# Kernel optimization log

Measured on AMD Instinct MI355X. Metric: run time of the kernel, lower is better.

Reference implementation:

```python
import math
import jax, jax.numpy as jnp
from jax import lax
import numpy as np

D_MODEL = 2048
BATCH = 4
SEQ = 4096
DEPTH = 2

CTX_LEN = 256
GRID_W = 64
NORM_EPS = 1e-6

HY_WIDTH = D_MODEL
HY_EMB = 33
HY_BANDS = (HY_EMB - 1) // 2
HY_FILTER_HIDDEN = 64
HY_FAST_DECAY_PCT = 0.3
HY_SLOW_DECAY_PCT = 1.5
HY_DECAY_TARGET = 1e-2

RET_HEADS = 8
RET_QK_DIM = D_MODEL // RET_HEADS
RET_V_DIM = 2 * D_MODEL // RET_HEADS
RET_QK_WIDTH = RET_HEADS * RET_QK_DIM
RET_V_WIDTH = RET_HEADS * RET_V_DIM
RET_CHUNK = 128
ROPE_BASE = 10000.0

SPLIT_SIZES = (RET_QK_WIDTH, RET_QK_WIDTH, RET_V_WIDTH, RET_V_WIDTH, 3 * HY_WIDTH, HY_WIDTH, 2 * D_MODEL)
IN_WIDTH = sum(SPLIT_SIZES)
ADA_WIDTH = 3 * D_MODEL


def rmsnorm(x, g):
    xf = x.astype(jnp.float32)
    y = xf * lax.rsqrt(jnp.mean(xf * xf, axis=-1, keepdims=True) + NORM_EPS)
    return (y * g.astype(jnp.float32)).astype(x.dtype)


def ada_modulation(cond, ada_w, ada_b):
    mod = jax.nn.silu(cond) @ ada_w + ada_b
    return jnp.split(mod, 3, axis=-1)


def short_conv(u, w, b):
    L = u.shape[1]
    up = jnp.pad(u, ((0, 0), (1, 1), (0, 0)))
    return up[:, 0:L] * w[0] + up[:, 1:L + 1] * w[1] + up[:, 2:L + 2] * w[2] + b


def hyena_filters(L, w1, b1, w2, b2, w3, b3, freq, w_out):
    t = jnp.linspace(0.0, 1.0, L, dtype=jnp.float32)[:, None]
    ang = 2.0 * math.pi * jnp.arange(L, dtype=jnp.float32)[:, None] / L
    f = jnp.linspace(1e-4, HY_BANDS - 1, HY_BANDS, dtype=jnp.float32)[None, :]
    z = jnp.concatenate([t, jnp.cos(f * ang), -jnp.sin(f * ang)], axis=-1).astype(w1.dtype)
    h = jnp.sin(freq * (z @ w1 + b1))
    h = jnp.sin(freq * (h @ w2 + b2))
    h = jnp.sin(freq * (h @ w3 + b3))
    h = (h @ w_out).astype(jnp.float32)
    max_decay = math.log(HY_DECAY_TARGET) / HY_FAST_DECAY_PCT
    min_decay = math.log(HY_DECAY_TARGET) / HY_SLOW_DECAY_PCT
    deltas = jnp.abs(jnp.linspace(min_decay, max_decay, HY_WIDTH, dtype=jnp.float32))
    window = jnp.exp(-t * deltas[None, :])
    return h[:, :HY_WIDTH] * window, h[:, HY_WIDTH:] * window


def fft_long_conv(u, hf, hb):
    L, C = hf.shape
    k = jnp.concatenate([hf, jnp.zeros((1, C), jnp.float32), hb[1:][::-1]], axis=0)
    kf = jnp.fft.rfft(k, n=2 * L, axis=0)
    uf = jnp.fft.rfft(u.astype(jnp.float32), n=2 * L, axis=1)
    y = jnp.fft.irfft(uf * kf[None], n=2 * L, axis=1)[:, :L]
    return y.astype(u.dtype)


def to_heads(u, d):
    B, L, _ = u.shape
    return u.reshape(B, L, RET_HEADS, d).transpose(0, 2, 1, 3).astype(jnp.float32)


def rotary_2d(u, row, col):
    dh = u.shape[-1]
    half, quarter = dh // 2, dh // 4
    inv = 1.0 / (ROPE_BASE ** (jnp.arange(quarter, dtype=jnp.float32) / quarter))

    def rot(part, pos):
        a = pos[:, None] * inv[None, :]
        cos, sin = jnp.cos(a), jnp.sin(a)
        p1, p2 = part[..., :quarter], part[..., quarter:]
        return jnp.concatenate([p1 * cos - p2 * sin, p1 * sin + p2 * cos], axis=-1)

    return jnp.concatenate([rot(u[..., :half], row), rot(u[..., half:], col)], axis=-1)


def retention_scan(q, k, v, log_gamma, s0):
    B, H, L, _ = q.shape
    dv = v.shape[-1]
    n = L // RET_CHUNK

    def chunks(u):
        return u.reshape(B, H, n, RET_CHUNK, u.shape[-1]).transpose(2, 0, 1, 3, 4)

    idx = jnp.arange(RET_CHUNK, dtype=jnp.float32)
    lg = log_gamma.astype(jnp.float32)[:, None]
    diff = idx[:, None] - idx[None, :]
    inner_decay = jnp.where(diff >= 0, jnp.exp(lg[:, :, None] * jnp.maximum(diff, 0.0)), 0.0)
    q_decay = jnp.exp(lg * (idx + 1.0))[:, :, None]
    k_decay = jnp.exp(lg * (RET_CHUNK - 1.0 - idx))[:, :, None]
    chunk_decay = jnp.exp(lg * RET_CHUNK)[:, :, None]

    def step(s, blk):
        qi, ki, vi = blk
        scores = jnp.einsum('bhqd,bhkd->bhqk', qi, ki) * inner_decay
        o = jnp.einsum('bhqk,bhkv->bhqv', scores, vi) + jnp.einsum('bhqd,bhdv->bhqv', qi * q_decay, s)
        s = s * chunk_decay + jnp.einsum('bhkd,bhkv->bhdv', ki * k_decay, vi)
        return s, o

    s, o = lax.scan(step, s0, (chunks(q), chunks(k), chunks(v)))
    return o.transpose(1, 2, 0, 3, 4).reshape(B, H, L, dv), s


def head_rmsnorm(o):
    return o * lax.rsqrt(jnp.mean(o * o, axis=-1, keepdims=True) + NORM_EPS)


def mixer(h, rope_pos, s0_f, s0_b, w_in, conv_w, conv_b, f_w1, f_b1, f_w2, f_b2, f_w3, f_b3,
          f_freq, f_wout, hy_bias, log_decay, w_hy_out, w_ret_out, w_o):
    B, L, _ = h.shape
    points = np.cumsum(SPLIT_SIZES)[:-1].tolist()
    q, k, v, ret_gate, hy_in, hy_gate, merge_gate = jnp.split(h @ w_in, points, axis=-1)

    hf, hb = hyena_filters(L, f_w1, f_b1, f_w2, f_b2, f_w3, f_b3, f_freq, f_wout)
    hv, hx0, hx1 = jnp.split(short_conv(hy_in, conv_w, conv_b), 3, axis=-1)
    hv = hv * hx1
    hv = fft_long_conv(hv, hf, hb) + hy_bias * hv
    hy_y = hv * hx0

    q = to_heads(q, RET_QK_DIM)
    k = to_heads(k, RET_QK_DIM) * (RET_QK_DIM ** -0.5)
    v = to_heads(v, RET_V_DIM)
    if rope_pos is not None:
        q = rotary_2d(q, rope_pos[0], rope_pos[1])
        k = rotary_2d(k, rope_pos[0], rope_pos[1])
    o_f, s_f = retention_scan(q, k, v, log_decay[0], s0_f)
    o_b, s_b = retention_scan(jnp.flip(q, 2), jnp.flip(k, 2), jnp.flip(v, 2), log_decay[1], s0_b)
    o = head_rmsnorm(o_f + jnp.flip(o_b, 2))
    ret_y = o.transpose(0, 2, 1, 3).reshape(B, L, RET_V_WIDTH).astype(h.dtype)

    g_hy, g_ret = jnp.split(merge_gate, 2, axis=-1)
    hy_out = (hy_y * jax.nn.silu(hy_gate)) @ w_hy_out
    ret_out = (ret_y * jax.nn.silu(ret_gate)) @ w_ret_out
    out = (jax.nn.sigmoid(g_hy) * hy_out + jax.nn.sigmoid(g_ret) * ret_out) @ w_o
    return out, s_f, s_b


def context_states(h_ctx, w_in, log_decay):
    kv = h_ctx @ w_in[:, RET_QK_WIDTH:2 * RET_QK_WIDTH + RET_V_WIDTH]
    k, v = jnp.split(kv, [RET_QK_WIDTH], axis=-1)
    k = to_heads(k, RET_QK_DIM) * (RET_QK_DIM ** -0.5)
    v = to_heads(v, RET_V_DIM)
    L = k.shape[2]
    pos = jnp.arange(L, dtype=jnp.float32)
    w_f = jnp.exp(log_decay[0][:, None] * (L - 1.0 - pos))
    w_b = jnp.exp(log_decay[1][:, None] * pos)
    s_f = jnp.einsum('bhld,hl,bhlv->bhdv', k, w_f, v)
    s_b = jnp.einsum('bhld,hl,bhlv->bhdv', k, w_b, v)
    return s_f, s_b


def setup_inputs(seed: int = 0) -> dict:
    key = jax.random.key(seed)
    ks = jax.random.split(key, 24)
    f32 = jnp.float32

    def nrm(k, shape, s):
        return jax.random.normal(k, shape, f32) * s

    base_decay = np.log(-np.log(1.0 - 2.0 ** (-5.0 - np.arange(RET_HEADS)))).astype(np.float32)
    return {
        "x": nrm(ks[0], (BATCH, SEQ, D_MODEL), 1.0),
        "c": nrm(ks[1], (BATCH, D_MODEL), 1.0),
        "ctx": nrm(ks[2], (BATCH, CTX_LEN, D_MODEL), 1.0),
        "c_ctx": nrm(ks[3], (D_MODEL,), 1.0),
        "ln_g": 1.0 + nrm(ks[4], (DEPTH, D_MODEL), 0.02),
        "ada_w": nrm(ks[5], (DEPTH, D_MODEL, ADA_WIDTH), 0.5 * D_MODEL ** -0.5),
        "ada_b": nrm(ks[6], (DEPTH, ADA_WIDTH), 0.02),
        "w_in": nrm(ks[7], (DEPTH, D_MODEL, IN_WIDTH), D_MODEL ** -0.5),
        "hy_conv_w": nrm(ks[8], (DEPTH, 3, 3 * HY_WIDTH), 3.0 ** -0.5),
        "hy_conv_b": nrm(ks[9], (DEPTH, 3 * HY_WIDTH), 0.02),
        "hy_filt_w1": nrm(ks[10], (DEPTH, HY_EMB, HY_FILTER_HIDDEN), HY_EMB ** -0.5),
        "hy_filt_b1": nrm(ks[11], (DEPTH, HY_FILTER_HIDDEN), 0.02),
        "hy_filt_w2": nrm(ks[12], (DEPTH, HY_FILTER_HIDDEN, HY_FILTER_HIDDEN), HY_FILTER_HIDDEN ** -0.5),
        "hy_filt_b2": nrm(ks[13], (DEPTH, HY_FILTER_HIDDEN), 0.02),
        "hy_filt_w3": nrm(ks[14], (DEPTH, HY_FILTER_HIDDEN, HY_FILTER_HIDDEN), HY_FILTER_HIDDEN ** -0.5),
        "hy_filt_b3": nrm(ks[15], (DEPTH, HY_FILTER_HIDDEN), 0.02),
        "hy_filt_freq": 1.0 + nrm(ks[16], (DEPTH, HY_FILTER_HIDDEN), 0.02),
        "hy_filt_wout": nrm(ks[17], (DEPTH, HY_FILTER_HIDDEN, 2 * HY_WIDTH), 0.2 * HY_FILTER_HIDDEN ** -0.5),
        "hy_bias": nrm(ks[18], (DEPTH, HY_WIDTH), 0.1),
        "ret_decay": jnp.asarray(base_decay)[None, None, :] + nrm(ks[19], (DEPTH, 2, RET_HEADS), 0.01),
        "w_hy_out": nrm(ks[20], (DEPTH, HY_WIDTH, D_MODEL), HY_WIDTH ** -0.5),
        "w_ret_out": nrm(ks[21], (DEPTH, RET_V_WIDTH, D_MODEL), RET_V_WIDTH ** -0.5),
        "w_o": nrm(ks[22], (DEPTH, D_MODEL, D_MODEL), D_MODEL ** -0.5),
        "final_g": 1.0 + nrm(ks[23], (D_MODEL,), 0.02),
    }


def reference(x, c, ctx, c_ctx, ln_g, ada_w, ada_b, w_in, hy_conv_w, hy_conv_b, hy_filt_w1,
              hy_filt_b1, hy_filt_w2, hy_filt_b2, hy_filt_w3, hy_filt_b3, hy_filt_freq,
              hy_filt_wout, hy_bias, ret_decay, w_hy_out, w_ret_out, w_o, final_g):
    B, L, _ = x.shape
    rows = L // GRID_W
    row = jnp.repeat(jnp.arange(rows, dtype=jnp.float32), GRID_W)
    col = jnp.tile(jnp.arange(GRID_W, dtype=jnp.float32), rows)
    zero_state = jnp.zeros((B, RET_HEADS, RET_QK_DIM, RET_V_DIM), jnp.float32)

    for i in range(DEPTH):
        log_decay = -jnp.exp(ret_decay[i].astype(jnp.float32))
        mixer_params = (w_in[i], hy_conv_w[i], hy_conv_b[i], hy_filt_w1[i], hy_filt_b1[i],
                        hy_filt_w2[i], hy_filt_b2[i], hy_filt_w3[i], hy_filt_b3[i],
                        hy_filt_freq[i], hy_filt_wout[i], hy_bias[i], log_decay,
                        w_hy_out[i], w_ret_out[i], w_o[i])

        sh_c, sc_c, g_c = ada_modulation(c_ctx[None, None, :], ada_w[i], ada_b[i])
        h_ctx = rmsnorm(ctx, ln_g[i]) * (1.0 + sc_c) + sh_c
        if i < DEPTH - 1:
            out_c, s_ctx_f, s_ctx_b = mixer(h_ctx, None, zero_state, zero_state, *mixer_params)
            ctx_next = ctx + g_c * out_c
        else:
            s_ctx_f, s_ctx_b = context_states(h_ctx, w_in[i], log_decay)
            ctx_next = ctx

        sh, sc, g = ada_modulation(c[:, None, :], ada_w[i], ada_b[i])
        h = rmsnorm(x, ln_g[i]) * (1.0 + sc) + sh
        out, _, _ = mixer(h, (row, col), s_ctx_f, s_ctx_b, *mixer_params)
        x = x + g * out
        ctx = ctx_next

    return rmsnorm(x, final_g)
```

## Files before the change

### kernel.hip

```cpp
#include <hip/hip_runtime.h>
#include <hip/hip_cooperative_groups.h>
#include <cstdio>
namespace cg = cooperative_groups;

typedef unsigned short bf16_t;
typedef short bf16x8 __attribute__((ext_vector_type(8)));
typedef float f32x4 __attribute__((ext_vector_type(4)));
typedef float f32x16 __attribute__((ext_vector_type(16)));
typedef unsigned u32x4 __attribute__((ext_vector_type(4)));
typedef unsigned u32x2 __attribute__((ext_vector_type(2)));
#define DI __device__ __forceinline__

DI int otid(int wid) { int t; asm volatile("v_mbcnt_lo_u32_b32 %0, -1, 0\n\tv_mbcnt_hi_u32_b32 %0, -1, %0" : "=v"(t)); return wid * 64 + t; }
DI float wsum(float v, int lane) {
#pragma unroll
  for (int o = 32; o > 0; o >>= 1) v += __int_as_float(__builtin_amdgcn_ds_bpermute((lane ^ o) << 2, __float_as_int(v)));
  return v; }
DI float bf2f(bf16_t u) { return __uint_as_float(((unsigned)u) << 16); }
typedef __bf16 bf16v2 __attribute__((ext_vector_type(2)));
typedef float f32v2 __attribute__((ext_vector_type(2)));
DI unsigned pk2(float lo, float hi) { f32v2 v = {lo, hi}; bf16v2 b = __builtin_convertvector(v, bf16v2); return __builtin_bit_cast(unsigned, b); }
DI bf16_t f2bf(float f) { return (bf16_t)(pk2(f, 0.f) & 0xffffu); }
DI float lo2f(unsigned u) { return __uint_as_float(u << 16); }
DI float hi2f(unsigned u) { return __uint_as_float(u & 0xffff0000u); }
DI float sigmoidf_(float v) { return 1.f / (1.f + __expf(-v)); }
DI float siluf_(float v) { return v / (1.f + __expf(-v)); }
// ... 263 lines not shown
  for (int q = 0; q < 4; ++q)
#pragma unroll
    for (int rr = 0; rr < 2; ++rr) { const int k = (tid >> 4) + 32 * rr, n = (tid & 15) * 4; float* t = tile + q * 4160 + k * 65 + n; const float4 x = v[q * 2 + rr]; t[0] = x.x; t[1] = x.y; t[2] = x.z; t[3] = x.w; }
  __syncthreads();
#pragma unroll
  for (int q = 0; q < 4; ++q) { const int n = tid >> 3, k8 = (tid & 7) * 8; const float* t = tile + q * 4160; u32x4 o;
#pragma unroll
    for (int e = 0; e < 4; ++e) o[e] = pk2(t[(k8 + 2 * e) * 65 + n] * scale, t[(k8 + 2 * e + 1) * 65 + n] * scale);
    *(u32x4*)(Wt + (size_t)(n0 + n) * K + k0 + q * 64 + k8) = o; }
  __syncthreads();
}
__device__ void phase_cvt(const Params& p, int l, unsigned char* shm) {
  float* tile = (float*)shm;
  for (int it = blockIdx.x; it < 4096; it += gridDim.x) {
    if (it < 3072) { const int kg = it & 7, n0 = (it >> 3) * 64;
      cvt_group(p.wid, p.w_in + (size_t)l * DM * INW, (bf16_t*)(p.ws + OFF_WTIN), DM, INW, kg * 256, n0, (n0 >= 2048 && n0 < 4096) ? 0.0625f : 1.f, tile); }
    else if (it < 3328) { const int e = it - 3072; cvt_group(p.wid, p.w_hy_out + (size_t)l * DM * DM, (bf16_t*)(p.ws + OFF_WTHY), DM, DM, (e & 7) * 256, (e >> 3) * 64, 1.f, tile); }
    else if (it < 3840) { const int e = it - 3328; cvt_group(p.wid, p.w_ret_out + (size_t)l * 4096 * DM, (bf16_t*)(p.ws + OFF_WTRET), 4096, DM, (e & 15) * 256, (e >> 4) * 64, 1.f, tile); }
    else { const int e = it - 3840; cvt_group(p.wid, p.w_o + (size_t)l * DM * DM, (bf16_t*)(p.ws + OFF_WTO), DM, DM, (e & 7) * 256, (e >> 3) * 64, 1.f, tile); }
  }
}

__device__ void filt_item(const Params& p, int l, int Ls, int T, bool isctx, unsigned char* shm) {
  float* z = (float*)shm; float* ha = z + 33 * 36; float* hb = ha + 33 * 64;
  const int tid = otid(p.wid);
  const float* w1 = p.fw1 + l * 33 * 64; const float* b1 = p.fb1 + l * 64; const float* w2 = p.fw2 + l * 4096; const float* b2 = p.fb2 + l * 64;
  const float* w3 = p.fw3 + l * 4096; const float* b3 = p.fb3 + l * 64; const float* fq = p.ffreq + l * 64; const float* wout = p.fwout + (size_t)l * 64 * 4096;
  for (int i = tid; i < 33 * 33; i += 512) { const int pl = i / 33, f = i % 33; int pp = T * 32 + pl; if (pp > Ls - 1) pp = Ls - 1;
    float val;
    if (f == 0) val = (float)pp / (float)(Ls - 1);
    else { const int j = (f - 1) & 15; const float fj = 1e-4f + (float)j * ((15.f - 1e-4f) / 15.f); const float ang = 6.283185307179586f * (float)pp / (float)Ls; const float a = fj * ang; val = (f <= 16) ? cosf(a) : -sinf(a); }
    z[pl * 36 + f] = val; }
  __syncthreads();
  for (int idx = tid; idx < 33 * 16; idx += 512) { const int pl = idx >> 4, j0 = (idx & 15) * 4; float a[4] = {0.f, 0.f, 0.f, 0.f};
#pragma unroll 3
    for (int k = 0; k < 33; ++k) { const float v = z[pl * 36 + k]; const float4 w = *(const float4*)(w1 + k * 64 + j0); a[0] += v * w.x; a[1] += v * w.y; a[2] += v * w.z; a[3] += v * w.w; }
#pragma unroll
    for (int e = 0; e < 4; ++e) ha[pl * 64 + j0 + e] = sinf(fq[j0 + e] * (a[e] + b1[j0 + e])); }
  __syncthreads();
  for (int idx = tid; idx < 33 * 16; idx += 512) { const int pl = idx >> 4, j0 = (idx & 15) * 4; float a[4] = {0.f, 0.f, 0.f, 0.f};
#pragma unroll 4
    for (int k = 0; k < 64; ++k) { const float v = ha[pl * 64 + k]; const float4 w = *(const float4*)(w2 + k * 64 + j0); a[0] += v * w.x; a[1] += v * w.y; a[2] += v * w.z; a[3] += v * w.w; }
#pragma unroll
    for (int e = 0; e < 4; ++e) hb[pl * 64 + j0 + e] = sinf(fq[j0 + e] * (a[e] + b2[j0 + e])); }
  __syncthreads();
  for (int idx = tid; idx < 33 * 16; idx += 512) { const int pl = idx >> 4, j0 = (idx & 15) * 4; float a[4] = {0.f, 0.f, 0.f, 0.f};
#pragma unroll 4
    for (int k = 0; k < 64; ++k) { const float v = hb[pl * 64 + k]; const float4 w = *(const float4*)(w3 + k * 64 + j0); a[0] += v * w.x; a[1] += v * w.y; a[2] += v * w.z; a[3] += v * w.w; }
#pragma unroll
    for (int e = 0; e < 4; ++e) ha[pl * 64 + j0 + e] = sinf(fq[j0 + e] * (a[e] + b3[j0 + e])); }
  __syncthreads();
  const int c2 = tid * 8; const bool isb = c2 >= 2048; const int cb = c2 & 2047;
  const float mind = logf(0.01f) / 1.5f, maxd = logf(0.01f) / 0.3f;
  bf16_t* G = (bf16_t*)(p.ws + OFF_G + (size_t)l * G_LAYER); float* GC = (float*)(p.ws + OFF_GC);
  for (int pgh = 0; pgh < 8; ++pgh) {
    const int pg = pgh >> 1, c4 = c2 + (pgh & 1) * 4;
    const int plb = pg * 8 + (isb ? 0 : 1);
    float acc[8][4];
#pragma unroll
    for (int e = 0; e < 8; ++e) { acc[e][0] = 0.f; acc[e][1] = 0.f; acc[e][2] = 0.f; acc[e][3] = 0.f; }
#pragma unroll 8
    for (int k = 0; k < 64; ++k) { const float4 wa = *(const float4*)(wout + k * 4096 + c4);
#pragma unroll
      for (int e = 0; e < 8; ++e) { const float h = ha[(plb + e) * 64 + k]; acc[e][0] += h * wa.x; acc[e][1] += h * wa.y; acc[e][2] += h * wa.z; acc[e][3] += h * wa.w; } }
    const int pp0 = T * 32 + plb;
#pragma unroll
    for (int cc = 0; cc < 4; ++cc) { const int c = (c4 & 2047) + cc; const float delta = fabsf(mind + (float)c * ((maxd - mind) / 2047.f));
      float v[8];
#pragma unroll
      for (int e = 0; e < 8; ++e) { const int pp = pp0 + e; v[e] = (pp < Ls) ? acc[e][cc] * __expf(-((float)pp / (float)(Ls - 1)) * delta) : 0.f; }
      if (!isctx) {
        bf16_t* Gc = G + (size_t)c * GLEN;
        if (isb) {
          if (pp0 == 0) { for (int e = 1; e < 8; ++e) Gc[LOFF + e] = f2bf(v[e]); }
          else { u32x4 o; o[0] = pk2(v[0], v[1]); o[1] = pk2(v[2], v[3]); o[2] = pk2(v[4], v[5]); o[3] = pk2(v[6], v[7]); *(u32x4*)(Gc + LOFF + pp0) = o; }
        } else {
          u32x4 o; o[0] = pk2(v[7], v[6]); o[1] = pk2(v[5], v[4]); o[2] = pk2(v[3], v[2]); o[3] = pk2(v[1], v[0]); *(u32x4*)(Gc + LOFF - pp0 - 7) = o;
        }
      } else {
        float* Gc = GC + (size_t)c * 512;
#pragma unroll
        for (int e = 0; e < 8; ++e) { const int pp = pp0 + e; if (isb) { if (pp >= 1 && pp < Ls) Gc[256 - pp] = v[e]; } else { if (pp < Ls) Gc[256 + pp] = v[e]; } }
      }
    }
  }
  if (T == 0 && !isb) {
#pragma unroll 1
    for (int cc = 0; cc < 8; ++cc) { float a = 0.f;
#pragma unroll 4
      for (int k = 0; k < 64; ++k) a += ha[k] * wout[k * 4096 + c2 + cc];
      if (!isctx) G[(size_t)(cb + cc) * GLEN + LOFF] = f2bf(a); else GC[(size_t)(cb + cc) * 512 + 256] = a; }
  }
  __syncthreads();
}
__device__ void phase_filters(const Params& p, unsigned char* shm) {
  for (int it = blockIdx.x; it < 264; it += gridDim.x) { if (it < 256) filt_item(p, it >> 7, SEQ, it & 127, false, shm); else filt_item(p, 0, CTXL, it - 256, true, shm); }
}

__device__ void phase_norm(const Params& p, int l) {
  const int lane = otid(p.wid) & 63, gw = blockIdx.x * 8 + (otid(p.wid) >> 6), nw = gridDim.x * 8;
  const float* mod = (const float*)(p.ws + OFF_MOD) + (size_t)l * 5 * 6144; const float* lng = p.ln_g + l * 2048;
  bf16_t* H = (bf16_t*)(p.ws + OFF_H);
  for (int r = gw; r < MT; r += nw) {
    const float* src; int j;
    if (r < NLAT) { src = (l == 0 ? p.x : p.out) + (size_t)r * 2048; j = r >> 12; }
    else { src = (l == 0 ? p.ctx : (const float*)(p.ws + OFF_CTXR)) + (size_t)(r - NLAT) * 2048; j = 4; }
    const float* sh = mod + j * 6144; const float* sc = sh + 2048;
    float4 v[8]; float ss = 0.f;
#pragma unroll
    for (int i = 0; i < 8; ++i) { v[i] = *(const float4*)(src + i * 256 + lane * 4); ss += v[i].x * v[i].x + v[i].y * v[i].y + v[i].z * v[i].z + v[i].w * v[i].w; }
    ss = wsum(ss, lane);
    const float rs = rsqrtf(ss * (1.f / 2048.f) + 1e-6f);
#pragma unroll
    for (int i = 0; i < 8; ++i) { const int col = i * 256 + lane * 4; const float4 g = *(const float4*)(lng + col), a = *(const float4*)(sc + col), b = *(const float4*)(sh + col);
      u32x2 o; o[0] = pk2(v[i].x * rs * g.x * (1.f + a.x) + b.x, v[i].y * rs * g.y * (1.f + a.y) + b.y); o[1] = pk2(v[i].z * rs * g.z * (1.f + a.z) + b.z, v[i].w * rs * g.w * (1.f + a.w) + b.w);
      *(u32x2*)(H + (size_t)r * 2048 + col) = o; }
  }
}
__device__ void phase_final(const Params& p) {
  const int lane = otid(p.wid) & 63, gw = blockIdx.x * 8 + (otid(p.wid) >> 6), nw = gridDim.x * 8;
  for (int r = gw; r < NLAT; r += nw) {
    float* src = p.out + (size_t)r * 2048; float4 v[8]; float ss = 0.f;
#pragma unroll
    for (int i = 0; i < 8; ++i) { v[i] = *(const float4*)(src + i * 256 + lane * 4); ss += v[i].x * v[i].x + v[i].y * v[i].y + v[i].z * v[i].z + v[i].w * v[i].w; }
    ss = wsum(ss, lane);
    const float rs = rsqrtf(ss * (1.f / 2048.f) + 1e-6f);
#pragma unroll
    for (int i = 0; i < 8; ++i) { const int col = i * 256 + lane * 4; const float4 g = *(const float4*)(p.final_g + col); float4 o; o.x = v[i].x * rs * g.x; o.y = v[i].y * rs * g.y; o.z = v[i].z * rs * g.z; o.w = v[i].w * rs * g.w; *(float4*)(src + col) = o; }
  }
}

DI void tok_tile(int tk, int& b, int& t0, bool& isctx) { if (tk < 256) { b = tk >> 6; t0 = (tk & 63) * 64; isctx = false; } else { b = (tk - 256) >> 2; t0 = ((tk - 256) & 3) * 64; isctx = true; } }
DI int tok_row(int b, int t, bool isctx) { return isctx ? NLAT + b * CTXL + t : b * SEQ + t; }

__device__ void phase_prep(const Params& p, int l, unsigned char* shm) {
  const int tid = otid(p.wid), lane = tid & 63;
  float2* cs = (float2*)shm;
  unsigned char* reg2 = shm + 32768;
  for (int i = tid; i < 4096; i += 512) { const int pos = i >> 6, j = i & 63; const float inv = 1.f / powf(10000.f, (float)j / 64.f); float s, c; sincosf((float)pos * inv, &s, &c); cs[i] = make_float2(c, s); }
  __syncthreads();
  { bf16_t* PQ = (bf16_t*)(p.ws + OFF_PQ); const int gw = blockIdx.x * 8 + (tid >> 6), nw = gridDim.x * 8;
    for (int r = gw; r < NLAT; r += nw) { const int t = r & 4095, rp = t >> 6, cp = t & 63; bf16_t* row = PQ + (size_t)r * 2048;
#pragma unroll 4
      for (int e = 0; e < 16; ++e) { const int i1 = (e >> 1) * 256 + (e & 1) * 128 + lane; const float2 v = cs[((e & 1) ? cp : rp) * 64 + lane];
        const float p1 = bf2f(row[i1]), p2 = bf2f(row[i1 + 64]); row[i1] = f2bf(p1 * v.x - p2 * v.y); row[i1 + 64] = f2bf(p1 * v.y + p2 * v.x); } } }
  { unsigned* tl = (unsigned*)reg2;
    bf16_t* tls = (bf16_t*)reg2;
    u32x4 pre[4];
#define PB_DECODE(it_) const int tk = (it_) / 24, sub = (it_) % 24; int b, t0; bool isctx; tok_tile(tk, b, t0, isctx); \
      bf16_t* src; int ld, co; bf16_t* dst; const bool isk = sub < 8; \
      if (isk) { src = (bf16_t*)(p.ws + OFF_PK); ld = 2048; co = sub * 256; dst = (bf16_t*)(p.ws + OFF_KT) + (size_t)((b * 8 + sub) * 256) * TT; } \
      else { const int hh = (sub - 8) >> 1, hf = (sub - 8) & 1; src = (bf16_t*)(p.ws + OFF_PV); ld = 4096; co = hh * 512 + hf * 256; dst = (bf16_t*)(p.ws + OFF_VT) + (size_t)((b * 8 + hh) * 512 + hf * 256) * TT; } \
      const int row0 = tok_row(b, t0, isctx), tt0 = isctx ? t0 : CTXL + t0;
#define PB_LOAD(it_) do { PB_DECODE(it_) (void)dst; (void)tt0; _Pragma("unroll") for (int e = 0; e < 4; ++e) { const int id = tid + 512 * e, row = id >> 5, pc = id & 31; pre[e] = *(const u32x4*)(src + (size_t)(row0 + row) * ld + co + pc * 8); } } while (0)
    const int nit = 272 * 24;
    if ((int)blockIdx.x < nit) PB_LOAD((int)blockIdx.x);
    for (int it = blockIdx.x; it < nit; it += gridDim.x) {
      PB_DECODE(it)
#pragma unroll
      for (int e = 0; e < 4; ++e) { const int id = tid + 512 * e, row = id >> 5, pc = id & 31; unsigned* d = tl + row * 129 + pc * 4; d[0] = pre[e][0]; d[1] = pre[e][1]; d[2] = pre[e][2]; d[3] = pre[e][3]; }
      if (it + (int)gridDim.x < nit) PB_LOAD(it + (int)gridDim.x);
      __syncthreads();
      if (isk && !isctx) {
#pragma unroll 4
        for (int e = 0; e < 16; ++e) { const int id = tid + 512 * e, tok = id >> 7, pr = id & 127, hf = pr >> 6, j = pr & 63; const int t = t0 + tok;
          const float2 v = cs[(hf ? (t & 63) : (t >> 6)) * 64 + j]; bf16_t* q = tls + tok * 258 + hf * 128 + j;
          const float p1 = bf2f(q[0]), p2 = bf2f(q[64]); q[0] = f2bf(p1 * v.x - p2 * v.y); q[64] = f2bf(p1 * v.y + p2 * v.x); }
        __syncthreads();
#pragma unroll
        for (int e = 0; e < 4; ++e) { const int id = tid + 512 * e, row = id >> 5, pc = id & 31; const unsigned* d = tl + row * 129 + pc * 4; u32x4 v; v[0] = d[0]; v[1] = d[1]; v[2] = d[2]; v[3] = d[3];
          *(u32x4*)(src + (size_t)(row0 + row) * ld + co + pc * 8) = v; }
      }
      { const int d = tid >> 1, th = (tid & 1) * 32;
#pragma unroll
        for (int q = 0; q < 4; ++q) { u32x4 o;
#pragma unroll
          for (int e = 0; e < 4; ++e) { const int tok = th + q * 8 + 2 * e; o[e] = (unsigned)tls[tok * 258 + d] | ((unsigned)tls[(tok + 1) * 258 + d] << 16); }
          *(u32x4*)(dst + (size_t)d * TT + tt0 + th + q * 8) = o; } }
      __syncthreads();
    }
#undef PB_DECODE
#undef PB_LOAD
  }
  { float* in = (float*)reg2;
    bf16_t* ut = (bf16_t*)(reg2 + 3 * 66 * 64 * 4);
    const bf16_t* PHY = (const bf16_t*)(p.ws + OFF_PHY); bf16_t* HV = (bf16_t*)(p.ws + OFF_HV); bf16_t* HX0 = (bf16_t*)(p.ws + OFF_HX0);
    const float* cw = p.conv_w + (size_t)l * 3 * 6144; const float* cb = p.conv_b + (size_t)l * 6144;
    const int nit = ((l == 0) ? 272 : 256) * 32;
    u32x4 pre[4];
#define PC_DECODE(it_) const int tk = (it_) >> 5, c0 = ((it_) & 31) * 64; int b, t0; bool isctx; tok_tile(tk, b, t0, isctx); const int Ls = isctx ? CTXL : SEQ; const int row0 = tok_row(b, t0, isctx);
#define PC_LOAD(it_) do { PC_DECODE(it_) _Pragma("unroll") for (int e = 0; e < 4; ++e) { const int id = tid + 512 * e; const int pi = id / 528, rem = id % 528, rr = rem >> 3, pc = rem & 7; const int t = t0 - 1 + rr; \
        u32x4 v; v[0] = 0u; v[1] = 0u; v[2] = 0u; v[3] = 0u; if (id < 1584 && t >= 0 && t < Ls) v = *(const u32x4*)(PHY + (size_t)(row0 - 1 + rr) * 6144 + pi * 2048 + c0 + pc * 8); pre[e] = v; } } while (0)
    if ((int)blockIdx.x < nit) PC_LOAD((int)blockIdx.x);
    for (int it = blockIdx.x; it < nit; it += gridDim.x) {
      PC_DECODE(it) (void)Ls;
#pragma unroll
      for (int e = 0; e < 4; ++e) { const int id = tid + 512 * e; if (id < 1584) { const int pi = id / 528, rem = id % 528, rr = rem >> 3, pc = rem & 7; const u32x4 v = pre[e];
        float* d = in + (pi * 66 + rr) * 64 + pc * 8;
        d[0] = lo2f(v[0]); d[1] = hi2f(v[0]); d[2] = lo2f(v[1]); d[3] = hi2f(v[1]); d[4] = lo2f(v[2]); d[5] = hi2f(v[2]); d[6] = lo2f(v[3]); d[7] = hi2f(v[3]); } }
      if (it + (int)gridDim.x < nit) PC_LOAD(it + (int)gridDim.x);
      __syncthreads();
      { const int c = tid & 63, tg = tid >> 6; float w[3][3], bb[3];
#pragma unroll
        for (int pi = 0; pi < 3; ++pi) { bb[pi] = cb[pi * 2048 + c0 + c];
#pragma unroll
          for (int k = 0; k < 3; ++k) w[pi][k] = cw[k * 6144 + pi * 2048 + c0 + c]; }
#pragma unroll
        for (int e = 0; e < 8; ++e) { const int tok = tg * 8 + e; float cv[3];
#pragma unroll
          for (int pi = 0; pi < 3; ++pi) cv[pi] = in[(pi * 66 + tok) * 64 + c] * w[pi][0] + in[(pi * 66 + tok + 1) * 64 + c] * w[pi][1] + in[(pi * 66 + tok + 2) * 64 + c] * w[pi][2] + bb[pi];
          const bf16_t hv = f2bf(cv[0] * cv[2]);
          HV[(size_t)(row0 + tok) * 2048 + c0 + c] = hv; HX0[(size_t)(row0 + tok) * 2048 + c0 + c] = f2bf(cv[1]); ut[c * 66 + tok] = hv; } }
      __syncthreads();
      { const int c = tid >> 3, pc = tid & 7; u32x4 o;
#pragma unroll
        for (int e = 0; e < 4; ++e) o[e] = (unsigned)ut[c * 66 + pc * 8 + 2 * e] | ((unsigned)ut[c * 66 + pc * 8 + 2 * e + 1] << 16);
        bf16_t* dst = isctx ? (bf16_t*)(p.ws + OFF_UTC) + ((size_t)(c0 + c) * NB + b) * CTXL + t0 + pc * 8 : (bf16_t*)(p.ws + OFF_UT) + ((size_t)(c0 + c) * NB + b) * SEQ + t0 + pc * 8;
        *(u32x4*)dst = o; }
    }
    __syncthreads();
#undef PC_DECODE
#undef PC_LOAD
  }
}

__device__ void phase_post(const Params& p, int l, unsigned char* shm) {
  const int tid = otid(p.wid), lane = tid & 63;
  const bf16_t* HV = (const bf16_t*)(p.ws + OFF_HV); const bf16_t* HX0 = (const bf16_t*)(p.ws + OFF_HX0); const bf16_t* PHG = (const bf16_t*)(p.ws + OFF_PHG);
  bf16_t* AH = (bf16_t*)(p.ws + OFF_H); const float* hbias = p.hy_bias + l * 2048;
  { float* yt = (float*)shm;
    const bf16_t* UT = (const bf16_t*)(p.ws + OFF_UT);
    const int nit = 256 * 32; u32x4 pre;
#define PA_LOAD(it_) do { const int tk_ = (it_) >> 5, c0_ = ((it_) & 31) * 64, b_ = tk_ >> 6, t0_ = (tk_ & 63) * 64; pre = *(const u32x4*)(UT + ((size_t)(c0_ + (tid >> 3)) * NB + b_) * SEQ + t0_ + (tid & 7) * 8); } while (0)
    if ((int)blockIdx.x < nit) PA_LOAD((int)blockIdx.x);
    for (int it = blockIdx.x; it < nit; it += gridDim.x) {
      const int tk = it >> 5, c0 = (it & 31) * 64, b = tk >> 6, t0 = (tk & 63) * 64, row0 = b * SEQ + t0;
      { const int c = tid >> 3, pc = tid & 7; const u32x4 v = pre; float* d = yt + c * 65 + pc * 8;
        d[0] = lo2f(v[0]); d[1] = hi2f(v[0]); d[2] = lo2f(v[1]); d[3] = hi2f(v[1]); d[4] = lo2f(v[2]); d[5] = hi2f(v[2]); d[6] = lo2f(v[3]); d[7] = hi2f(v[3]); }
      if (it + (int)gridDim.x < nit) PA_LOAD(it + (int)gridDim.x);
      __syncthreads();
      { const int c = tid & 63, tg = tid >> 6; const float hb = hbias[c0 + c];
#pragma unroll
        for (int e = 0; e < 8; ++e) { const int tok = tg * 8 + e; const size_t o = (size_t)(row0 + tok) * 2048 + c0 + c;
          const float hv = bf2f(HV[o]); AH[o] = f2bf((yt[c * 65 + tok] + hb * hv) * bf2f(HX0[o]) * siluf_(bf2f(PHG[o]))); } }
      __syncthreads();
    }
#undef PA_LOAD
  }
  if (l == 0) { float* gc = (float*)shm; float* us = gc + 32 * 512;
    const bf16_t* UTC = (const bf16_t*)(p.ws + OFF_UTC); const float* GC = (const float*)(p.ws + OFF_GC);
    for (int it = blockIdx.x; it < 16 * 64; it += gridDim.x) {
      const int tk = it >> 6, c0 = (it & 63) * 32, b = tk >> 2, t0 = (tk & 3) * 64, row0 = NLAT + b * CTXL + t0;
      for (int i = tid; i < 32 * 512; i += 512) gc[i] = GC[(size_t)(c0 + (i >> 9)) * 512 + (i & 511)];
      for (int i = tid; i < 32 * 256; i += 512) us[i] = bf2f(UTC[((size_t)(c0 + (i >> 8)) * NB + b) * CTXL + (i & 255)]);
      __syncthreads();
      { const int t = tid & 63, cg4 = tid >> 6;
#pragma unroll 1
        for (int e = 0; e < 4; ++e) { const int c = cg4 * 4 + e; const float* g = gc + c * 512 + 256 + t0 + t; const float* u = us + c * 256; float a = 0.f;
          for (int s = 0; s < 256; ++s) a += u[s] * g[-s];
          const size_t o = (size_t)(row0 + t) * 2048 + c0 + c; const float hv = bf2f(HV[o]);
          AH[o] = f2bf((a + hbias[c0 + c] * hv) * bf2f(HX0[o]) * siluf_(bf2f(PHG[o]))); } }
      __syncthreads();
    }
  }
  { bf16_t* OF = (bf16_t*)(p.ws + OFF_OF); const bf16_t* OB = (const bf16_t*)(p.ws + OFF_OB); const bf16_t* RG = (const bf16_t*)(p.ws + OFF_PRG);
    const int gw = blockIdx.x * 8 + (tid >> 6), nw = gridDim.x * 8; const int nrows = (l == 0) ? MT : NLAT;
#pragma unroll 2
    for (int it = gw; it < nrows * 8; it += nw) { const size_t o = (size_t)(it >> 3) * 4096 + (it & 7) * 512 + lane * 8;
      const u32x4 a = *(const u32x4*)(OF + o), bq = *(const u32x4*)(OB + o), g = *(const u32x4*)(RG + o);
      float v[8]; float ss = 0.f;
#pragma unroll
      for (int e = 0; e < 4; ++e) { v[2 * e] = lo2f(a[e]) + lo2f(bq[e]); v[2 * e + 1] = hi2f(a[e]) + hi2f(bq[e]); ss += v[2 * e] * v[2 * e] + v[2 * e + 1] * v[2 * e + 1]; }
      ss = wsum(ss, lane);
      const float rs = rsqrtf(ss * (1.f / 512.f) + 1e-6f);
      u32x4 r;
#pragma unroll
      for (int e = 0; e < 4; ++e) r[e] = pk2(v[2 * e] * rs * siluf_(lo2f(g[e])), v[2 * e + 1] * rs * siluf_(hi2f(g[e])));
      *(u32x4*)(OF + o) = r; }
  }
}

__device__ void phase_conv(const Params& p, int l, unsigned char* shm) {
  const int tid = otid(p.wid), lane = tid & 63, wid = tid >> 6;
  bf16_t* Gs = (bf16_t*)shm;
  bf16_t* Us = (bf16_t*)(shm + 2 * GLEN * 2);
  { unsigned zz = 0u; asm volatile("" : "+v"(zz)); u32x4 z; z[0] = zz; z[1] = zz; z[2] = zz; z[3] = zz; for (int i = tid; i < 2 * 4 * USTR / 8; i += 512) ((u32x4*)Us)[i] = z; }
  __syncthreads();
  const int ch = wid >> 2, q = wid & 3, i = lane & 31, g = lane >> 5, a_l = i >> 2, b = i & 3;
// ... 129 lines not shown
      } else {
        f32x16 in_;
#pragma unroll
        for (int e = 0; e < 16; ++e) in_[e] = 0.f;
        in_ = mma_tile<64>(in_, Vts + t_lo * 32 * TS, TS, Ps + t_hi * 32 * TS, TS, lane);
        const unsigned ob = (unsigned)(row0 + qi) * 4096u + (unsigned)(h * 512 + sl * 64 + t_lo * 32 + 4 * g);
#pragma unroll
        for (int r4 = 0; r4 < 4; ++r4) { u32x2 o; o[0] = pk2(in_[4 * r4] + qd * cross[4 * r4], in_[4 * r4 + 1] + qd * cross[4 * r4 + 1]); o[1] = pk2(in_[4 * r4 + 2] + qd * cross[4 * r4 + 2], in_[4 * r4 + 3] + qd * cross[4 * r4 + 3]);
          *(u32x2*)(O + (ob + (unsigned)(8 * r4))) = o; }
      }
    }
    __syncthreads();
  }
#undef RET_CHUNK
#undef RET_LOAD
}

__global__ void __launch_bounds__(512, 2) mega(Params p_in) {
  Params p = p_in; p.wid = __builtin_amdgcn_readfirstlane((int)(threadIdx.x >> 6));
  extern __shared__ __attribute__((aligned(16))) unsigned char shm[];
  cg::grid_group grid = cg::this_grid();
  PG8_LAS unsigned char* lds = (PG8_LAS unsigned char*)shm;
  const bf16_t* H = (const bf16_t*)(p.ws + OFF_H);
  phase_filters(p, shm); phase_mod(p, shm);
  grid.sync();
  for (int l = 0; l < 2; ++l) {
    phase_cvt(p, l, shm); phase_norm(p, l);
    grid.sync();
    { pg8::Gemm g; g.wid = p.wid; g.A = H; g.Bt = (const bf16_t*)(p.ws + OFF_WTIN); g.M = MT; g.N = INW; g.K = DM;
      pg8::Order S; S.init(64, 96, (int)gridDim.x, (int)blockIdx.x, 4, l == 0 ? 96 : 24, l == 0 ? 0 : 8);
      EpiG1 E; E.ws = p.ws; pg8::gemm_phase<EpiG1, pg8::Order>(lds, g, S, E); }
    grid.sync();
    phase_prep(p, l, shm);
    grid.sync();
    phase_conv(p, l, shm); phase_ret(p, l, shm);
    grid.sync();
    phase_post(p, l, shm);
    grid.sync();
    { const int nM = (l == 0) ? 68 : 64;
      pg8::Order S; S.init(nM, 8, (int)gridDim.x, (int)blockIdx.x, 0, 0, 0);
      { pg8::Gemm g; g.wid = p.wid; g.A = H; g.Bt = (const bf16_t*)(p.ws + OFF_WTHY); g.M = nM * 256; g.N = DM; g.K = DM; EpiG23<0> E; E.ws = p.ws; pg8::gemm_phase<EpiG23<0>, pg8::Order>(lds, g, S, E); }
      { pg8::Gemm g; g.wid = p.wid; g.A = (const bf16_t*)(p.ws + OFF_OF); g.Bt = (const bf16_t*)(p.ws + OFF_WTRET); g.M = nM * 256; g.N = DM; g.K = 4096; EpiG23<1> E; E.ws = p.ws; pg8::gemm_phase<EpiG23<1>, pg8::Order>(lds, g, S, E); }
      grid.sync();
      { pg8::Gemm g; g.wid = p.wid; g.A = (const bf16_t*)(p.ws + OFF_T1); g.Bt = (const bf16_t*)(p.ws + OFF_WTO); g.M = nM * 256; g.N = DM; g.K = DM;
        EpiG4 E; E.xin = (l == 0) ? p.x : p.out; E.cin = p.ctx; E.xout = p.out; E.cout = (float*)(p.ws + OFF_CTXR); E.mod = (const float*)(p.ws + OFF_MOD) + (size_t)l * 5 * 6144;
        pg8::gemm_phase<EpiG4, pg8::Order>(lds, g, S, E); } }
    grid.sync();
  }
  phase_final(p);
}

extern "C" void kernel_launch(void* const* d_in, const int* in_sizes, int n_in, void* d_out, int out_size, void* d_ws, size_t ws_size, hipStream_t stream) {
  constexpr size_t kDynLds = 157696;
  static int grid_blocks = 0;
  if (!grid_blocks) {
    hipFuncSetAttribute((const void*)mega, hipFuncAttributeMaxDynamicSharedMemorySize, (int)kDynLds);
    int dev = 0, cus = 0, per_cu = 0;
    hipGetDevice(&dev);
    hipDeviceGetAttribute(&cus, hipDeviceAttributeMultiprocessorCount, dev);
    hipOccupancyMaxActiveBlocksPerMultiprocessor(&per_cu, (const void*)mega, 512, kDynLds);
// ... 15 lines not shown
```

Measured before the change: 8.503 ms.

## Vectorize prep/post elementwise passes and halve filter work items

Hyena filter generation is split into twice as many smaller tiles (16 positions each), which spreads the work over more blocks. The rotary pass, the short-conv pass, the transpose and the post-gate pass now use 128-bit packed loads and stores instead of scalar bf16 accesses. The gate-post LDS layout is changed to suit the new access pattern. A compile-time PROBE macro adds optional repetition of phases for timing, and it is off by default. Risks include new LDS bank conflicts from the transposed writes and more per-item overhead in the filter phase.

```diff
diff --git a/kernel.hip b/kernel.hip
--- a/kernel.hip
+++ b/kernel.hip
@@ -2,6 +2,9 @@
 #include <hip/hip_cooperative_groups.h>
 #include <cstdio>
 namespace cg = cooperative_groups;
+#ifndef PROBE
+#define PROBE 0
+#endif
 
 typedef unsigned short bf16_t;
 typedef short bf16x8 __attribute__((ext_vector_type(8)));
@@ -311,29 +314,29 @@
 }
 
 __device__ void filt_item(const Params& p, int l, int Ls, int T, bool isctx, unsigned char* shm) {
-  float* z = (float*)shm; float* ha = z + 33 * 36; float* hb = ha + 33 * 64;
+  float* z = (float*)shm; float* ha = z + 17 * 36; float* hb = ha + 17 * 64;
   const int tid = otid(p.wid);
   const float* w1 = p.fw1 + l * 33 * 64; const float* b1 = p.fb1 + l * 64; const float* w2 = p.fw2 + l * 4096; const float* b2 = p.fb2 + l * 64;
   const float* w3 = p.fw3 + l * 4096; const float* b3 = p.fb3 + l * 64; const float* fq = p.ffreq + l * 64; const float* wout = p.fwout + (size_t)l * 64 * 4096;
-  for (int i = tid; i < 33 * 33; i += 512) { const int pl = i / 33, f = i % 33; int pp = T * 32 + pl; if (pp > Ls - 1) pp = Ls - 1;
+  for (int i = tid; i < 17 * 33; i += 512) { const int pl = i / 33, f = i % 33; int pp = T * 16 + pl; if (pp > Ls - 1) pp = Ls - 1;
     float val;
     if (f == 0) val = (float)pp / (float)(Ls - 1);
     else { const int j = (f - 1) & 15; const float fj = 1e-4f + (float)j * ((15.f - 1e-4f) / 15.f); const float ang = 6.283185307179586f * (float)pp / (float)Ls; const float a = fj * ang; val = (f <= 16) ? cosf(a) : -sinf(a); }
     z[pl * 36 + f] = val; }
   __syncthreads();
-  for (int idx = tid; idx < 33 * 16; idx += 512) { const int pl = idx >> 4, j0 = (idx & 15) * 4; float a[4] = {0.f, 0.f, 0.f, 0.f};
+  for (int idx = tid; idx < 17 * 16; idx += 512) { const int pl = idx >> 4, j0 = (idx & 15) * 4; float a[4] = {0.f, 0.f, 0.f, 0.f};
 #pragma unroll 3
     for (int k = 0; k < 33; ++k) { const float v = z[pl * 36 + k]; const float4 w = *(const float4*)(w1 + k * 64 + j0); a[0] += v * w.x; a[1] += v * w.y; a[2] += v * w.z; a[3] += v * w.w; }
 #pragma unroll
     for (int e = 0; e < 4; ++e) ha[pl * 64 + j0 + e] = sinf(fq[j0 + e] * (a[e] + b1[j0 + e])); }
   __syncthreads();
-  for (int idx = tid; idx < 33 * 16; idx += 512) { const int pl = idx >> 4, j0 = (idx & 15) * 4; float a[4] = {0.f, 0.f, 0.f, 0.f};
+  for (int idx = tid; idx < 17 * 16; idx += 512) { const int pl = idx >> 4, j0 = (idx & 15) * 4; float a[4] = {0.f, 0.f, 0.f, 0.f};
 #pragma unroll 4
     for (int k = 0; k < 64; ++k) { const float v = ha[pl * 64 + k]; const float4 w = *(const float4*)(w2 + k * 64 + j0); a[0] += v * w.x; a[1] += v * w.y; a[2] += v * w.z; a[3] += v * w.w; }
 #pragma unroll
     for (int e = 0; e < 4; ++e) hb[pl * 64 + j0 + e] = sinf(fq[j0 + e] * (a[e] + b2[j0 + e])); }
   __syncthreads();
-  for (int idx = tid; idx < 33 * 16; idx += 512) { const int pl = idx >> 4, j0 = (idx & 15) * 4; float a[4] = {0.f, 0.f, 0.f, 0.f};
+  for (int idx = tid; idx < 17 * 16; idx += 512) { const int pl = idx >> 4, j0 = (idx & 15) * 4; float a[4] = {0.f, 0.f, 0.f, 0.f};
 #pragma unroll 4
     for (int k = 0; k < 64; ++k) { const float v = hb[pl * 64 + k]; const float4 w = *(const float4*)(w3 + k * 64 + j0); a[0] += v * w.x; a[1] += v * w.y; a[2] += v * w.z; a[3] += v * w.w; }
 #pragma unroll
@@ -342,7 +345,7 @@
   const int c2 = tid * 8; const bool isb = c2 >= 2048; const int cb = c2 & 2047;
   const float mind = logf(0.01f) / 1.5f, maxd = logf(0.01f) / 0.3f;
   bf16_t* G = (bf16_t*)(p.ws + OFF_G + (size_t)l * G_LAYER); float* GC = (float*)(p.ws + OFF_GC);
-  for (int pgh = 0; pgh < 8; ++pgh) {
+  for (int pgh = 0; pgh < 4; ++pgh) {
     const int pg = pgh >> 1, c4 = c2 + (pgh & 1) * 4;
     const int plb = pg * 8 + (isb ? 0 : 1);
     float acc[8][4];
@@ -352,7 +355,7 @@
     for (int k = 0; k < 64; ++k) { const float4 wa = *(const float4*)(wout + k * 4096 + c4);
 #pragma unroll
       for (int e = 0; e < 8; ++e) { const float h = ha[(plb + e) * 64 + k]; acc[e][0] += h * wa.x; acc[e][1] += h * wa.y; acc[e][2] += h * wa.z; acc[e][3] += h * wa.w; } }
-    const int pp0 = T * 32 + plb;
+    const int pp0 = T * 16 + plb;
 #pragma unroll
     for (int cc = 0; cc < 4; ++cc) { const int c = (c4 & 2047) + cc; const float delta = fabsf(mind + (float)c * ((maxd - mind) / 2047.f));
       float v[8];
@@ -383,7 +386,7 @@
   __syncthreads();
 }
 __device__ void phase_filters(const Params& p, unsigned char* shm) {
-  for (int it = blockIdx.x; it < 264; it += gridDim.x) { if (it < 256) filt_item(p, it >> 7, SEQ, it & 127, false, shm); else filt_item(p, 0, CTXL, it - 256, true, shm); }
+  for (int it = blockIdx.x; it < 528; it += gridDim.x) { if (it < 512) filt_item(p, it >> 8, SEQ, it & 255, false, shm); else filt_item(p, 0, CTXL, it - 512, true, shm); }
 }
 
 __device__ void phase_norm(const Params& p, int l) {
@@ -422,18 +425,23 @@
 DI void tok_tile(int tk, int& b, int& t0, bool& isctx) { if (tk < 256) { b = tk >> 6; t0 = (tk & 63) * 64; isctx = false; } else { b = (tk - 256) >> 2; t0 = ((tk - 256) & 3) * 64; isctx = true; } }
 DI int tok_row(int b, int t, bool isctx) { return isctx ? NLAT + b * CTXL + t : b * SEQ + t; }
 
-__device__ void phase_prep(const Params& p, int l, unsigned char* shm) {
+__device__ void phase_prep(const Params& p, int l, unsigned char* shm, int mask) {
   const int tid = otid(p.wid), lane = tid & 63;
   float2* cs = (float2*)shm;
   unsigned char* reg2 = shm + 32768;
   for (int i = tid; i < 4096; i += 512) { const int pos = i >> 6, j = i & 63; const float inv = 1.f / powf(10000.f, (float)j / 64.f); float s, c; sincosf((float)pos * inv, &s, &c); cs[i] = make_float2(c, s); }
   __syncthreads();
-  { bf16_t* PQ = (bf16_t*)(p.ws + OFF_PQ); const int gw = blockIdx.x * 8 + (tid >> 6), nw = gridDim.x * 8;
+  if (mask & 1) { bf16_t* PQ = (bf16_t*)(p.ws + OFF_PQ); const int gw = blockIdx.x * 8 + (tid >> 6), nw = gridDim.x * 8;
+#pragma unroll 2
     for (int r = gw; r < NLAT; r += nw) { const int t = r & 4095, rp = t >> 6, cp = t & 63; bf16_t* row = PQ + (size_t)r * 2048;
-#pragma unroll 4
-      for (int e = 0; e < 16; ++e) { const int i1 = (e >> 1) * 256 + (e & 1) * 128 + lane; const float2 v = cs[((e & 1) ? cp : rp) * 64 + lane];
-        const float p1 = bf2f(row[i1]), p2 = bf2f(row[i1 + 64]); row[i1] = f2bf(p1 * v.x - p2 * v.y); row[i1 + 64] = f2bf(p1 * v.y + p2 * v.x); } } }
-  { unsigned* tl = (unsigned*)reg2;
+#pragma unroll
+      for (int e = 0; e < 2; ++e) { const int cmb = lane + 64 * e, hh = cmb >> 4, hf = (cmb >> 3) & 1, j8 = (cmb & 7) * 8; bf16_t* q = row + hh * 256 + hf * 128 + j8;
+        const u32x4 a = *(const u32x4*)q, bq = *(const u32x4*)(q + 64); const float2* cp2 = cs + (hf ? cp : rp) * 64 + j8; u32x4 oa, ob;
+#pragma unroll
+        for (int w = 0; w < 4; ++w) { const float2 v0 = cp2[2 * w], v1 = cp2[2 * w + 1]; const float p10 = lo2f(a[w]), p11 = hi2f(a[w]), p20 = lo2f(bq[w]), p21 = hi2f(bq[w]);
+          oa[w] = pk2(p10 * v0.x - p20 * v0.y, p11 * v1.x - p21 * v1.y); ob[w] = pk2(p10 * v0.y + p20 * v0.x, p11 * v1.y + p21 * v1.x); }
+        *(u32x4*)q = oa; *(u32x4*)(q + 64) = ob; } } }
+  if (mask & 2) { unsigned* tl = (unsigned*)reg2;
     bf16_t* tls = (bf16_t*)reg2;
     u32x4 pre[4];
 #define PB_DECODE(it_) const int tk = (it_) / 24, sub = (it_) % 24; int b, t0; bool isctx; tok_tile(tk, b, t0, isctx); \
@@ -460,18 +468,20 @@
         for (int e = 0; e < 4; ++e) { const int id = tid + 512 * e, row = id >> 5, pc = id & 31; const unsigned* d = tl + row * 129 + pc * 4; u32x4 v; v[0] = d[0]; v[1] = d[1]; v[2] = d[2]; v[3] = d[3];
           *(u32x4*)(src + (size_t)(row0 + row) * ld + co + pc * 8) = v; }
       }
-      { const int d = tid >> 1, th = (tid & 1) * 32;
-#pragma unroll
-        for (int q = 0; q < 4; ++q) { u32x4 o;
-#pragma unroll
-          for (int e = 0; e < 4; ++e) { const int tok = th + q * 8 + 2 * e; o[e] = (unsigned)tls[tok * 258 + d] | ((unsigned)tls[(tok + 1) * 258 + d] << 16); }
-          *(u32x4*)(dst + (size_t)d * TT + tt0 + th + q * 8) = o; } }
+      { const int d2 = tid & 127, tg = (tid >> 7) * 16; unsigned w[16];
+#pragma unroll
+        for (int e = 0; e < 16; ++e) w[e] = tl[(tg + e) * 129 + d2];
+#pragma unroll
+        for (int q = 0; q < 2; ++q) { u32x4 o0, o1;
+#pragma unroll
+          for (int e = 0; e < 4; ++e) { const unsigned x = w[q * 8 + 2 * e], y = w[q * 8 + 2 * e + 1]; o0[e] = (x & 0xffffu) | (y << 16); o1[e] = (x >> 16) | (y & 0xffff0000u); }
+          *(u32x4*)(dst + (size_t)(2 * d2) * TT + tt0 + tg + q * 8) = o0; *(u32x4*)(dst + (size_t)(2 * d2 + 1) * TT + tt0 + tg + q * 8) = o1; } }
       __syncthreads();
     }
 #undef PB_DECODE
 #undef PB_LOAD
   }
-  { float* in = (float*)reg2;
+  if (mask & 4) { float* in = (float*)reg2;
     bf16_t* ut = (bf16_t*)(reg2 + 3 * 66 * 64 * 4);
     const bf16_t* PHY = (const bf16_t*)(p.ws + OFF_PHY); bf16_t* HV = (bf16_t*)(p.ws + OFF_HV); bf16_t* HX0 = (bf16_t*)(p.ws + OFF_HX0);
     const float* cw = p.conv_w + (size_t)l * 3 * 6144; const float* cb = p.conv_b + (size_t)l * 6144;
@@ -486,20 +496,25 @@
 #pragma unroll
       for (int e = 0; e < 4; ++e) { const int id = tid + 512 * e; if (id < 1584) { const int pi = id / 528, rem = id % 528, rr = rem >> 3, pc = rem & 7; const u32x4 v = pre[e];
         float* d = in + (pi * 66 + rr) * 64 + pc * 8;
-        d[0] = lo2f(v[0]); d[1] = hi2f(v[0]); d[2] = lo2f(v[1]); d[3] = hi2f(v[1]); d[4] = lo2f(v[2]); d[5] = hi2f(v[2]); d[6] = lo2f(v[3]); d[7] = hi2f(v[3]); } }
+        *(float4*)d = make_float4(lo2f(v[0]), hi2f(v[0]), lo2f(v[1]), hi2f(v[1])); *(float4*)(d + 4) = make_float4(lo2f(v[2]), hi2f(v[2]), lo2f(v[3]), hi2f(v[3])); } }
       if (it + (int)gridDim.x < nit) PC_LOAD(it + (int)gridDim.x);
       __syncthreads();
-      { const int c = tid & 63, tg = tid >> 6; float w[3][3], bb[3];
-#pragma unroll
-        for (int pi = 0; pi < 3; ++pi) { bb[pi] = cb[pi * 2048 + c0 + c];
-#pragma unroll
-          for (int k = 0; k < 3; ++k) w[pi][k] = cw[k * 6144 + pi * 2048 + c0 + c]; }
-#pragma unroll
-        for (int e = 0; e < 8; ++e) { const int tok = tg * 8 + e; float cv[3];
-#pragma unroll
-          for (int pi = 0; pi < 3; ++pi) cv[pi] = in[(pi * 66 + tok) * 64 + c] * w[pi][0] + in[(pi * 66 + tok + 1) * 64 + c] * w[pi][1] + in[(pi * 66 + tok + 2) * 64 + c] * w[pi][2] + bb[pi];
-          const bf16_t hv = f2bf(cv[0] * cv[2]);
-          HV[(size_t)(row0 + tok) * 2048 + c0 + c] = hv; HX0[(size_t)(row0 + tok) * 2048 + c0 + c] = f2bf(cv[1]); ut[c * 66 + tok] = hv; } }
+      { const int cg8 = (tid & 7) * 8, tok = tid >> 3;
+        float cv[3][8];
+#pragma unroll
+        for (int pi = 0; pi < 3; ++pi) { const float* wp = cw + pi * 2048 + c0 + cg8;
+          const float4 ba = *(const float4*)(cb + pi * 2048 + c0 + cg8), bb = *(const float4*)(cb + pi * 2048 + c0 + cg8 + 4);
+          cv[pi][0] = ba.x; cv[pi][1] = ba.y; cv[pi][2] = ba.z; cv[pi][3] = ba.w; cv[pi][4] = bb.x; cv[pi][5] = bb.y; cv[pi][6] = bb.z; cv[pi][7] = bb.w;
+#pragma unroll
+          for (int k = 0; k < 3; ++k) { const float4 wa = *(const float4*)(wp + k * 6144), wb = *(const float4*)(wp + k * 6144 + 4);
+            const float* ip = in + (pi * 66 + tok + k) * 64 + cg8; const float4 xa = *(const float4*)ip, xb = *(const float4*)(ip + 4);
+            cv[pi][0] += xa.x * wa.x; cv[pi][1] += xa.y * wa.y; cv[pi][2] += xa.z * wa.z; cv[pi][3] += xa.w * wa.w; cv[pi][4] += xb.x * wb.x; cv[pi][5] += xb.y * wb.y; cv[pi][6] += xb.z * wb.z; cv[pi][7] += xb.w * wb.w; } }
+        u32x4 hvp, hxp;
+#pragma unroll
+        for (int e = 0; e < 4; ++e) { hvp[e] = pk2(cv[0][2 * e] * cv[2][2 * e], cv[0][2 * e + 1] * cv[2][2 * e + 1]); hxp[e] = pk2(cv[1][2 * e], cv[1][2 * e + 1]); }
+        *(u32x4*)(HV + (size_t)(row0 + tok) * 2048 + c0 + cg8) = hvp; *(u32x4*)(HX0 + (size_t)(row0 + tok) * 2048 + c0 + cg8) = hxp;
+#pragma unroll
+        for (int e = 0; e < 4; ++e) { ut[(cg8 + 2 * e) * 66 + tok] = (bf16_t)(hvp[e] & 0xffffu); ut[(cg8 + 2 * e + 1) * 66 + tok] = (bf16_t)(hvp[e] >> 16); } }
       __syncthreads();
       { const int c = tid >> 3, pc = tid & 7; u32x4 o;
 #pragma unroll
@@ -513,46 +528,52 @@
   }
 }
 
-__device__ void phase_post(const Params& p, int l, unsigned char* shm) {
+__device__ void phase_post(const Params& p, int l, unsigned char* shm, int mask) {
   const int tid = otid(p.wid), lane = tid & 63;
   const bf16_t* HV = (const bf16_t*)(p.ws + OFF_HV); const bf16_t* HX0 = (const bf16_t*)(p.ws + OFF_HX0); const bf16_t* PHG = (const bf16_t*)(p.ws + OFF_PHG);
   bf16_t* AH = (bf16_t*)(p.ws + OFF_H); const float* hbias = p.hy_bias + l * 2048;
-  { float* yt = (float*)shm;
+  if (mask & 1) { float* yt = (float*)shm;
     const bf16_t* UT = (const bf16_t*)(p.ws + OFF_UT);
     const int nit = 256 * 32; u32x4 pre;
 #define PA_LOAD(it_) do { const int tk_ = (it_) >> 5, c0_ = ((it_) & 31) * 64, b_ = tk_ >> 6, t0_ = (tk_ & 63) * 64; pre = *(const u32x4*)(UT + ((size_t)(c0_ + (tid >> 3)) * NB + b_) * SEQ + t0_ + (tid & 7) * 8); } while (0)
     if ((int)blockIdx.x < nit) PA_LOAD((int)blockIdx.x);
     for (int it = blockIdx.x; it < nit; it += gridDim.x) {
       const int tk = it >> 5, c0 = (it & 31) * 64, b = tk >> 6, t0 = (tk & 63) * 64, row0 = b * SEQ + t0;
-      { const int c = tid >> 3, pc = tid & 7; const u32x4 v = pre; float* d = yt + c * 65 + pc * 8;
-        d[0] = lo2f(v[0]); d[1] = hi2f(v[0]); d[2] = lo2f(v[1]); d[3] = hi2f(v[1]); d[4] = lo2f(v[2]); d[5] = hi2f(v[2]); d[6] = lo2f(v[3]); d[7] = hi2f(v[3]); }
+      { const int c = tid >> 3, pc = tid & 7; const u32x4 v = pre; float* d = yt + (pc * 8) * 65 + c;
+        d[0] = lo2f(v[0]); d[65] = hi2f(v[0]); d[130] = lo2f(v[1]); d[195] = hi2f(v[1]); d[260] = lo2f(v[2]); d[325] = hi2f(v[2]); d[390] = lo2f(v[3]); d[455] = hi2f(v[3]); }
       if (it + (int)gridDim.x < nit) PA_LOAD(it + (int)gridDim.x);
       __syncthreads();
-      { const int c = tid & 63, tg = tid >> 6; const float hb = hbias[c0 + c];
-#pragma unroll
-        for (int e = 0; e < 8; ++e) { const int tok = tg * 8 + e; const size_t o = (size_t)(row0 + tok) * 2048 + c0 + c;
-          const float hv = bf2f(HV[o]); AH[o] = f2bf((yt[c * 65 + tok] + hb * hv) * bf2f(HX0[o]) * siluf_(bf2f(PHG[o]))); } }
+      { const int cg8 = (tid & 7) * 8, tok = tid >> 3; const size_t o = (size_t)(row0 + tok) * 2048 + c0 + cg8;
+        const u32x4 hv = *(const u32x4*)(HV + o), hx = *(const u32x4*)(HX0 + o), hg = *(const u32x4*)(PHG + o);
+        const float4 ba = *(const float4*)(hbias + c0 + cg8), bb = *(const float4*)(hbias + c0 + cg8 + 4);
+        const float hb[8] = {ba.x, ba.y, ba.z, ba.w, bb.x, bb.y, bb.z, bb.w}; const float* yp = yt + tok * 65 + cg8; u32x4 r;
+#pragma unroll
+        for (int e = 0; e < 4; ++e) { const float a0 = (yp[2 * e] + hb[2 * e] * lo2f(hv[e])) * lo2f(hx[e]) * siluf_(lo2f(hg[e])), a1 = (yp[2 * e + 1] + hb[2 * e + 1] * hi2f(hv[e])) * hi2f(hx[e]) * siluf_(hi2f(hg[e])); r[e] = pk2(a0, a1); }
+        *(u32x4*)(AH + o) = r; }
       __syncthreads();
     }
 #undef PA_LOAD
   }
-  if (l == 0) { float* gc = (float*)shm; float* us = gc + 32 * 512;
+  if (l == 0 && (mask & 2)) { float* gc = (float*)shm; float* us = gc + 32 * 512;
     const bf16_t* UTC = (const bf16_t*)(p.ws + OFF_UTC); const float* GC = (const float*)(p.ws + OFF_GC);
     for (int it = blockIdx.x; it < 16 * 64; it += gridDim.x) {
       const int tk = it >> 6, c0 = (it & 63) * 32, b = tk >> 2, t0 = (tk & 3) * 64, row0 = NLAT + b * CTXL + t0;
+#pragma unroll 8
       for (int i = tid; i < 32 * 512; i += 512) gc[i] = GC[(size_t)(c0 + (i >> 9)) * 512 + (i & 511)];
+#pragma unroll 8
       for (int i = tid; i < 32 * 256; i += 512) us[i] = bf2f(UTC[((size_t)(c0 + (i >> 8)) * NB + b) * CTXL + (i & 255)]);
       __syncthreads();
       { const int t = tid & 63, cg4 = tid >> 6;
 #pragma unroll 1
         for (int e = 0; e < 4; ++e) { const int c = cg4 * 4 + e; const float* g = gc + c * 512 + 256 + t0 + t; const float* u = us + c * 256; float a = 0.f;
+#pragma unroll 8
           for (int s = 0; s < 256; ++s) a += u[s] * g[-s];
           const size_t o = (size_t)(row0 + t) * 2048 + c0 + c; const float hv = bf2f(HV[o]);
           AH[o] = f2bf((a + hbias[c0 + c] * hv) * bf2f(HX0[o]) * siluf_(bf2f(PHG[o]))); } }
       __syncthreads();
     }
   }
-  { bf16_t* OF = (bf16_t*)(p.ws + OFF_OF); const bf16_t* OB = (const bf16_t*)(p.ws + OFF_OB); const bf16_t* RG = (const bf16_t*)(p.ws + OFF_PRG);
+  if (mask & 4) { bf16_t* OF = (bf16_t*)(p.ws + OFF_OF); const bf16_t* OB = (const bf16_t*)(p.ws + OFF_OB); const bf16_t* RG = (const bf16_t*)(p.ws + OFF_PRG);
     const int gw = blockIdx.x * 8 + (tid >> 6), nw = gridDim.x * 8; const int nrows = (l == 0) ? MT : NLAT;
 #pragma unroll 2
     for (int it = gw; it < nrows * 8; it += nw) { const size_t o = (size_t)(it >> 3) * 4096 + (it & 7) * 512 + lane * 8;
@@ -728,20 +749,24 @@
   cg::grid_group grid = cg::this_grid();
   PG8_LAS unsigned char* lds = (PG8_LAS unsigned char*)shm;
   const bf16_t* H = (const bf16_t*)(p.ws + OFF_H);
-  phase_filters(p, shm); phase_mod(p, shm);
+#pragma unroll 1
+  for (int rep = 0; rep < (PROBE == 1 ? 2 : 1); ++rep) { phase_filters(p, shm); phase_mod(p, shm); }
   grid.sync();
   for (int l = 0; l < 2; ++l) {
-    phase_cvt(p, l, shm); phase_norm(p, l);
+#pragma unroll 1
+    for (int rep = 0; rep < (PROBE == 1 ? 2 : 1); ++rep) { phase_cvt(p, l, shm); phase_norm(p, l); }
     grid.sync();
     { pg8::Gemm g; g.wid = p.wid; g.A = H; g.Bt = (const bf16_t*)(p.ws + OFF_WTIN); g.M = MT; g.N = INW; g.K = DM;
       pg8::Order S; S.init(64, 96, (int)gridDim.x, (int)blockIdx.x, 4, l == 0 ? 96 : 24, l == 0 ? 0 : 8);
       EpiG1 E; E.ws = p.ws; pg8::gemm_phase<EpiG1, pg8::Order>(lds, g, S, E); }
     grid.sync();
-    phase_prep(p, l, shm);
+#pragma unroll 1
+    for (int rep = 0; rep < (PROBE == 2 ? 2 : 1); ++rep) phase_prep(p, l, shm, rep ? 4 : 7);
     grid.sync();
     phase_conv(p, l, shm); phase_ret(p, l, shm);
     grid.sync();
-    phase_post(p, l, shm);
+#pragma unroll 1
+    for (int rep = 0; rep < (PROBE == 2 ? 2 : 1); ++rep) phase_post(p, l, shm, rep ? 3 : 7);
     grid.sync();
     { const int nM = (l == 0) ? 68 : 64;
       pg8::Order S; S.init(nM, 8, (int)gridDim.x, (int)blockIdx.x, 0, 0, 0);
```

New measurement: 8.153 ms. -4.1%, faster.
